# Performance work log

Hardware: AMD Instinct MI355X
Metric: run time of the kernel (lower is better)

Reference implementation:

```python
"""One inference step (prompt group + sample group, shared weights) of a hybrid decoder layer stack.

Layer (pre-RMSNorm, plain residual adds):
  x = x + 0.5 * SwiGLU_1(RMSNorm(x))                      # macaron half-step FFN
  h = RMSNorm(x); z = h @ w_in                            # ONE combined input projection
      columns of z partitioned into an mLSTM head group (4 heads, qk 128, v 128)
      and a GLA head group (4 heads, k 64, v 128)
  x = x + concat(mLSTM(z_mlstm), GLA(z_gla)) @ w_out     # ONE output projection
  x = x + CrossAttn(RMSNorm(x), memory K/V)              # 4 heads over 256 memory tokens
  x = x + 0.5 * SwiGLU_2(RMSNorm(x))
Final RMSNorm after the stack.

Inputs: x_prompt (BATCH, SEQ, D_MODEL) at positions 0..SEQ-1 with zero initial state;
        x_sample (DEC_BATCH, DEC_SEQ, D_MODEL) at positions PAST_LEN.. continuing carried state;
        mem_prompt (BATCH, 256, D_MODEL);
        cache_mem_k / cache_mem_v (DEPTH, DEC_BATCH, 256, 4, 256);
        state_mlstm_c (DEPTH, DEC_BATCH, 4, 128, 128)  stabilised matrix memory C[k, v];
        state_mlstm_n (DEPTH, DEC_BATCH, 4, 128)        stabilised normaliser;
        state_mlstm_m (DEPTH, DEC_BATCH, 4)             running-max stabiliser;
        state_gla_s   (DEPTH, DEC_BATCH, 4, 64, 128)   GLA state S[k, v];
        then the weights (per-layer weights carry a leading DEPTH axis).
Returns the tuple
  (y_prompt (BATCH, SEQ, D_MODEL), y_sample (DEC_BATCH, DEC_SEQ, D_MODEL),
   mem_k_prompt (DEPTH, BATCH, 256, 4, 256), mem_v_prompt (DEPTH, BATCH, 256, 4, 256),
   mlstm_c_prompt (DEPTH, BATCH, 4, 128, 128), mlstm_n_prompt (DEPTH, BATCH, 4, 128),
   mlstm_m_prompt (DEPTH, BATCH, 4), gla_s_prompt (DEPTH, BATCH, 4, 64, 128),
   mlstm_c_sample (DEPTH, DEC_BATCH, 4, 128, 128), mlstm_n_sample (DEPTH, DEC_BATCH, 4, 128),
   mlstm_m_sample (DEPTH, DEC_BATCH, 4), gla_s_sample (DEPTH, DEC_BATCH, 4, 64, 128)).
"""
import jax, jax.numpy as jnp
from jax import lax
import numpy as np

D_MODEL = 1024
BATCH = 8
SEQ = 2048
DEPTH = 1
DEC_BATCH = 128
DEC_SEQ = 4

ML_HEADS = 4
ML_DK = 128
ML_DV = 128
GLA_HEADS = 4
GLA_DK = 64
GLA_DV = 128
GLA_RANK = 16
GLA_TAU = 16.0
MIX_WIDTH = ML_HEADS * ML_DV + GLA_HEADS * GLA_DV
CHUNK = 64
N_MEM = 256
XA_HEADS = 4
XA_DH = D_MODEL // XA_HEADS
D_FF = 2816
EPS = 1e-6
IN_SIZES = (ML_HEADS * ML_DK, ML_HEADS * ML_DK, ML_HEADS * ML_DV, ML_HEADS, ML_HEADS, ML_HEADS * ML_DV,
            GLA_HEADS * GLA_DK, GLA_HEADS * GLA_DK, GLA_HEADS * GLA_DV, GLA_RANK, GLA_HEADS * GLA_DV)
D_IN = sum(IN_SIZES)


def _rmsnorm(x, g):
    xf = x.astype(jnp.float32)
    y = xf * lax.rsqrt(jnp.mean(xf * xf, axis=-1, keepdims=True) + EPS)
    return (y * g.astype(jnp.float32)).astype(x.dtype)


def _head_rmsnorm(h, g):
    hf = h.astype(jnp.float32)
    y = hf * lax.rsqrt(jnp.mean(hf * hf, axis=-1, keepdims=True) + EPS)
    return y * g.astype(jnp.float32).reshape(h.shape[-2:])


def _swiglu(x, wg, wu, wd):
    return (jax.nn.silu(x @ wg) * (x @ wu)) @ wd


def _chunk_len(T):
    return CHUNK if T % CHUNK == 0 else T


def _to_chunks(a, L):
    B, T = a.shape[:2]
    return jnp.moveaxis(a.reshape((B, T // L, L) + a.shape[2:]), 1, 0)


def _from_chunks(a):
    a = jnp.moveaxis(a, 0, 1)
    return a.reshape((a.shape[0], a.shape[1] * a.shape[2]) + a.shape[3:])


def _mlstm(q, k, v, i_pre, logf, C0, n0, m0):
    """Stabilised mLSTM, chunkwise-parallel and exactly equal to the per-token recurrence
    m_t = max(logf_t + m_{t-1}, i_t); C_t = e^{logf_t+m_{t-1}-m_t} C_{t-1} + e^{i_t-m_t} k_t v_t^T;
    n_t likewise; h_t = (q_t C_t) / max(|q_t . n_t|, e^{-m_t}).
    q,k (B,T,H,DK), v (B,T,H,DV), i_pre/logf (B,T,H); C0 (B,H,DK,DV), n0 (B,H,DK), m0 (B,H)."""
    L = _chunk_len(q.shape[1])
    mask = jnp.tril(jnp.ones((L, L), dtype=bool))[None, :, :, None]

    def step(carry, inp):
        C, n, m = carry
        qc, kc, vc, ic, fc = inp
        b = jnp.cumsum(fc, axis=1)
        a = b + m[:, None, :]
        Dm = jnp.where(mask, b[:, :, None, :] - b[:, None, :, :] + ic[:, None, :, :], -jnp.inf)
        mt = jnp.maximum(a, jnp.max(Dm, axis=2))
        w_inter = jnp.exp(a - mt)
        W = jnp.exp(Dm - mt[:, :, None, :])
        s = jnp.einsum('bthd,bshd->btsh', qc, kc) * W
        num = jnp.einsum('btsh,bshv->bthv', s, vc) + w_inter[..., None] * jnp.einsum('bthd,bhdv->bthv', qc, C)
        den = jnp.sum(s, axis=2) + w_inter * jnp.einsum('bthd,bhd->bth', qc, n)
        h = num / jnp.maximum(jnp.abs(den), jnp.exp(-mt))[..., None]
        wL = W[:, -1]
        iL = w_inter[:, -1]
        C_new = iL[..., None, None] * C + jnp.einsum('bsh,bshd,bshv->bhdv', wL, kc, vc)
        n_new = iL[..., None] * n + jnp.einsum('bsh,bshd->bhd', wL, kc)
        return (C_new, n_new, mt[:, -1]), h

    xs = (_to_chunks(q, L), _to_chunks(k, L), _to_chunks(v, L), _to_chunks(i_pre, L), _to_chunks(logf, L))
    init = (C0.astype(jnp.float32), n0.astype(jnp.float32), m0.astype(jnp.float32))
    (C, n, m), h = lax.scan(step, init, xs)
    return _from_chunks(h), C, n, m


def _gla(q, k, v, loga, S0):
    """Gated linear attention, chunked and exactly equal to S_t = diag(alpha_t) S_{t-1} + k_t^T v_t,
    o_t = q_t S_t. q,k,loga (B,T,H,DK), v (B,T,H,DV), S0 (B,H,DK,DV)."""
    L = _chunk_len(q.shape[1])
    mask = jnp.tril(jnp.ones((L, L), dtype=bool))[None, :, :, None, None]

    def step(S, inp):
        qc, kc, vc, lc = inp
        Bc = jnp.cumsum(lc, axis=1)
        o_inter = jnp.einsum('bthd,bhdv->bthv', qc * jnp.exp(Bc), S)
        decay = jnp.exp(jnp.where(mask, Bc[:, :, None] - Bc[:, None, :], -jnp.inf))
        A = jnp.einsum('bthd,bshd,btshd->btsh', qc, kc, decay)
        o = o_inter + jnp.einsum('btsh,bshv->bthv', A, vc)
        BL = Bc[:, -1]
        S_new = jnp.exp(BL)[..., None] * S + jnp.einsum('bshd,bshv->bhdv', kc * jnp.exp(BL[:, None] - Bc), vc)
        return S_new, o

    xs = (_to_chunks(q, L), _to_chunks(k, L), _to_chunks(v, L), _to_chunks(loga, L))
    S, o = lax.scan(step, S0.astype(jnp.float32), xs)
    return _from_chunks(o), S


def _layer(x, mem_k, mem_v, C0, n0, m0, S0, w):
    Bsz, T, _ = x.shape
    f32 = jnp.float32
    x = x + 0.5 * _swiglu(_rmsnorm(x, w['ffn1_norm_g']), w['ffn1_w_gate'], w['ffn1_w_up'], w['ffn1_w_down'])
    z = _rmsnorm(x, w['mix_norm_g']) @ w['w_in']
    mq, mk, mv, mi, mf, mo, gq, gk, gv, ga, gg = jnp.split(z, np.cumsum(IN_SIZES)[:-1].tolist(), axis=-1)
    mq = mq.reshape(Bsz, T, ML_HEADS, ML_DK).astype(f32)
    mk = mk.reshape(Bsz, T, ML_HEADS, ML_DK).astype(f32) * (ML_DK ** -0.5)
    mv = mv.reshape(Bsz, T, ML_HEADS, ML_DV).astype(f32)
    i_pre = (mi + w['mlstm_b_i']).astype(f32)
    logf = jax.nn.log_sigmoid((mf + w['mlstm_b_f']).astype(f32))
    h_ml, C, n, m = _mlstm(mq, mk, mv, i_pre, logf, C0, n0, m0)
    y_ml = jax.nn.sigmoid(mo.astype(f32)) * _head_rmsnorm(h_ml, w['mlstm_out_g']).reshape(Bsz, T, ML_HEADS * ML_DV)
    gq = gq.reshape(Bsz, T, GLA_HEADS, GLA_DK).astype(f32) * (GLA_DK ** -0.5)
    gk = gk.reshape(Bsz, T, GLA_HEADS, GLA_DK).astype(f32)
    gv = gv.reshape(Bsz, T, GLA_HEADS, GLA_DV).astype(f32)
    loga = jax.nn.log_sigmoid((ga @ w['gla_w_a2'] + w['gla_b_a']).astype(f32)) / GLA_TAU
    loga = loga.reshape(Bsz, T, GLA_HEADS, GLA_DK)
    h_gla, S = _gla(gq, gk, gv, loga, S0)
    y_gla = jax.nn.silu(gg.astype(f32)) * _head_rmsnorm(h_gla, w['gla_out_g']).reshape(Bsz, T, GLA_HEADS * GLA_DV)
    y_mix = jnp.concatenate([y_ml, y_gla], axis=-1).astype(x.dtype)
    x = x + y_mix @ w['w_out']
    q = (_rmsnorm(x, w['xattn_norm_g']) @ w['xattn_w_q']).reshape(Bsz, T, XA_HEADS, XA_DH)
    s = jnp.einsum('bthd,bmhd->bhtm', q.astype(f32), mem_k.astype(f32)) * (XA_DH ** -0.5)
    p = jax.nn.softmax(s, axis=-1)
    o = jnp.einsum('bhtm,bmhd->bthd', p, mem_v.astype(f32)).reshape(Bsz, T, D_MODEL).astype(x.dtype)
    x = x + o @ w['xattn_w_o']
    x = x + 0.5 * _swiglu(_rmsnorm(x, w['ffn2_norm_g']), w['ffn2_w_gate'], w['ffn2_w_up'], w['ffn2_w_down'])
    return x, C.astype(C0.dtype), n.astype(n0.dtype), m.astype(m0.dtype), S.astype(S0.dtype)


def setup_inputs(seed: int = 0) -> dict:
    key = jax.random.key(seed)
    ks = list(jax.random.split(key, 40))
    ctr = [0]

    def nrm(shape, scale=1.0):
        k = ks[ctr[0]]
        ctr[0] += 1
        return scale * jax.random.normal(k, shape, jnp.float32)

    def gain(n):
        return 1.0 + 0.02 * nrm((DEPTH, n))

    d = {}
    d['x_prompt'] = nrm((BATCH, SEQ, D_MODEL))
    d['x_sample'] = nrm((DEC_BATCH, DEC_SEQ, D_MODEL))
    d['mem_prompt'] = nrm((BATCH, N_MEM, D_MODEL))
    d['cache_mem_k'] = nrm((DEPTH, DEC_BATCH, N_MEM, XA_HEADS, XA_DH))
    d['cache_mem_v'] = nrm((DEPTH, DEC_BATCH, N_MEM, XA_HEADS, XA_DH))
    d['state_mlstm_c'] = nrm((DEPTH, DEC_BATCH, ML_HEADS, ML_DK, ML_DV), 0.3)
    d['state_mlstm_n'] = nrm((DEPTH, DEC_BATCH, ML_HEADS, ML_DK), 0.3)
    d['state_mlstm_m'] = nrm((DEPTH, DEC_BATCH, ML_HEADS))
    d['state_gla_s'] = nrm((DEPTH, DEC_BATCH, GLA_HEADS, GLA_DK, GLA_DV), 0.3)
    d['ffn1_norm_g'] = gain(D_MODEL)
    d['ffn1_w_gate'] = nrm((DEPTH, D_MODEL, D_FF), D_MODEL ** -0.5)
    d['ffn1_w_up'] = nrm((DEPTH, D_MODEL, D_FF), D_MODEL ** -0.5)
    d['ffn1_w_down'] = nrm((DEPTH, D_FF, D_MODEL), D_FF ** -0.5)
    d['mix_norm_g'] = gain(D_MODEL)
    d['w_in'] = nrm((DEPTH, D_MODEL, D_IN), D_MODEL ** -0.5)
    d['mlstm_b_i'] = nrm((DEPTH, ML_HEADS), 0.1)
    d['mlstm_b_f'] = jnp.linspace(3.0, 6.0, ML_HEADS, dtype=jnp.float32)[None, :] + nrm((DEPTH, ML_HEADS), 0.1)
    d['mlstm_out_g'] = gain(ML_HEADS * ML_DV)
    d['gla_w_a2'] = nrm((DEPTH, GLA_RANK, GLA_HEADS * GLA_DK), GLA_RANK ** -0.5)
    d['gla_b_a'] = nrm((DEPTH, GLA_HEADS * GLA_DK), 0.1)
    d['gla_out_g'] = gain(GLA_HEADS * GLA_DV)
    d['w_out'] = nrm((DEPTH, MIX_WIDTH, D_MODEL), MIX_WIDTH ** -0.5)
    d['xattn_norm_g'] = gain(D_MODEL)
    d['mem_norm_g'] = gain(D_MODEL)
    d['xattn_w_q'] = nrm((DEPTH, D_MODEL, D_MODEL), D_MODEL ** -0.5)
    d['xattn_w_k'] = nrm((DEPTH, D_MODEL, D_MODEL), D_MODEL ** -0.5)
    d['xattn_w_v'] = nrm((DEPTH, D_MODEL, D_MODEL), D_MODEL ** -0.5)
    d['xattn_w_o'] = nrm((DEPTH, D_MODEL, D_MODEL), D_MODEL ** -0.5)
    d['ffn2_norm_g'] = gain(D_MODEL)
    d['ffn2_w_gate'] = nrm((DEPTH, D_MODEL, D_FF), D_MODEL ** -0.5)
    d['ffn2_w_up'] = nrm((DEPTH, D_MODEL, D_FF), D_MODEL ** -0.5)
    d['ffn2_w_down'] = nrm((DEPTH, D_FF, D_MODEL), D_FF ** -0.5)
    d['final_norm_g'] = 1.0 + 0.02 * nrm((D_MODEL,))
    return d


def reference(x_prompt, x_sample, mem_prompt, cache_mem_k, cache_mem_v, state_mlstm_c, state_mlstm_n,
              state_mlstm_m, state_gla_s, ffn1_norm_g, ffn1_w_gate, ffn1_w_up, ffn1_w_down, mix_norm_g, w_in,
              mlstm_b_i, mlstm_b_f, mlstm_out_g, gla_w_a2, gla_b_a, gla_out_g, w_out, xattn_norm_g, mem_norm_g,
              xattn_w_q, xattn_w_k, xattn_w_v, xattn_w_o, ffn2_norm_g, ffn2_w_gate, ffn2_w_up, ffn2_w_down,
              final_norm_g):
    layer_w = dict(ffn1_norm_g=ffn1_norm_g, ffn1_w_gate=ffn1_w_gate, ffn1_w_up=ffn1_w_up, ffn1_w_down=ffn1_w_down,
                   mix_norm_g=mix_norm_g, w_in=w_in, mlstm_b_i=mlstm_b_i, mlstm_b_f=mlstm_b_f,
                   mlstm_out_g=mlstm_out_g, gla_w_a2=gla_w_a2, gla_b_a=gla_b_a, gla_out_g=gla_out_g, w_out=w_out,
                   xattn_norm_g=xattn_norm_g, mem_norm_g=mem_norm_g, xattn_w_q=xattn_w_q, xattn_w_k=xattn_w_k,
                   xattn_w_v=xattn_w_v, xattn_w_o=xattn_w_o, ffn2_norm_g=ffn2_norm_g, ffn2_w_gate=ffn2_w_gate,
                   ffn2_w_up=ffn2_w_up, ffn2_w_down=ffn2_w_down)
    Bp = x_prompt.shape[0]
    dt = x_prompt.dtype
    xp, xs = x_prompt, x_sample
    mk_l, mv_l, cp_l, np_l, mp_l, sp_l, cs_l, ns_l, ms_l, ss_l = [], [], [], [], [], [], [], [], [], []
    for l in range(DEPTH):
        w = {name: arr[l] for name, arr in layer_w.items()}
        mem_n = _rmsnorm(mem_prompt, w['mem_norm_g'])
        mem_k_p = (mem_n @ w['xattn_w_k']).reshape(Bp, N_MEM, XA_HEADS, XA_DH)
        mem_v_p = (mem_n @ w['xattn_w_v']).reshape(Bp, N_MEM, XA_HEADS, XA_DH)
        c0 = jnp.zeros((Bp, ML_HEADS, ML_DK, ML_DV), dt)
        n0 = jnp.zeros((Bp, ML_HEADS, ML_DK), dt)
        m0 = jnp.zeros((Bp, ML_HEADS), dt)
        s0 = jnp.zeros((Bp, GLA_HEADS, GLA_DK, GLA_DV), dt)
        xp, c_p, n_p, m_p, s_p = _layer(xp, mem_k_p, mem_v_p, c0, n0, m0, s0, w)
        xs, c_s, n_s, m_s, s_s = _layer(xs, cache_mem_k[l], cache_mem_v[l], state_mlstm_c[l], state_mlstm_n[l],
                                        state_mlstm_m[l], state_gla_s[l], w)
        mk_l.append(mem_k_p)
        mv_l.append(mem_v_p)
        cp_l.append(c_p)
        np_l.append(n_p)
        mp_l.append(m_p)
        sp_l.append(s_p)
        cs_l.append(c_s)
        ns_l.append(n_s)
        ms_l.append(m_s)
        ss_l.append(s_s)
    y_prompt = _rmsnorm(xp, final_norm_g)
    y_sample = _rmsnorm(xs, final_norm_g)
    return (y_prompt, y_sample, jnp.stack(mk_l), jnp.stack(mv_l), jnp.stack(cp_l), jnp.stack(np_l),
            jnp.stack(mp_l), jnp.stack(sp_l), jnp.stack(cs_l), jnp.stack(ns_l), jnp.stack(ms_l), jnp.stack(ss_l))
```

## Files before the change

kernel.hip:

```cpp
#include <hip/hip_runtime.h>
#include <cstdio>
#ifdef __HIPCC__
#define SHD __host__ __device__ __forceinline__
#else
#define SHD inline
#include <cmath>
#endif
namespace scf {
struct Dm { int D, B, T, SB, ST, MLH, DK, DV, GH, GDK, GDV, RANK, NMEM, XH, XDH, FF, DIN, pad; float eps, tau; };
SHD float log_sigmoidf(float x) { return x < 0.f ? x - log1pf(expf(x)) : -log1pf(expf(-x)); }
SHD float sigmoidf_(float x) { return 1.f / (1.f + expf(-x)); }
struct KRstd { const float* x; float* rs; int D; float eps;
  SHD void operator()(long r) const { const float* p = x + r * D; float s = 0.f; for (int k = 0; k < D; ++k) s += p[k] * p[k]; rs[r] = 1.f / sqrtf(s / D + eps); } };
struct KGemm { const float* A; const float* W; const float* g; const float* rs; const float* base; float* C; int K, N, ldc; float alpha;
  SHD void operator()(long i) const { const int n4 = N / 4; const long m = i / n4; const int n = (int)(i % n4) * 4; const float* a = A + m * K; const float* w = W + n;
    float c0 = 0.f, c1 = 0.f, c2 = 0.f, c3 = 0.f;
    for (int k = 0; k < K; ++k) { const float av = g ? a[k] * g[k] : a[k]; const float* wr = w + (long)k * N; c0 += av * wr[0]; c1 += av * wr[1]; c2 += av * wr[2]; c3 += av * wr[3]; }
    const float s = (rs ? rs[m] : 1.f) * alpha; float* o = C + m * ldc + n; const float* b = base ? base + m * ldc + n : nullptr;
    o[0] = (b ? b[0] : 0.f) + s * c0; o[1] = (b ? b[1] : 0.f) + s * c1; o[2] = (b ? b[2] : 0.f) + s * c2; o[3] = (b ? b[3] : 0.f) + s * c3; } };
struct KFfnUp { const float* A; const float* Wg; const float* Wu; const float* g; const float* rs; float* H; int K, N;
  SHD void operator()(long i) const { const int n2 = N / 2; const long m = i / n2; const int n = (int)(i % n2) * 2; const float* a = A + m * K;
    float g0 = 0.f, g1 = 0.f, u0 = 0.f, u1 = 0.f;
    for (int k = 0; k < K; ++k) { const float av = a[k] * g[k]; const float* wg = Wg + (long)k * N + n; const float* wu = Wu + (long)k * N + n; g0 += av * wg[0]; g1 += av * wg[1]; u0 += av * wu[0]; u1 += av * wu[1]; }
    const float s = rs[m]; g0 *= s; g1 *= s; u0 *= s; u1 *= s;
    H[m * N + n] = g0 * sigmoidf_(g0) * u0; H[m * N + n + 1] = g1 * sigmoidf_(g1) * u1; } };
struct ZOff { int mq, mk, mv, mi, mf, mo, gq, gk, gv, ga, gg; };
SHD ZOff zoff(const Dm& d) { ZOff o; int c = 0; o.mq = c; c += d.MLH * d.DK; o.mk = c; c += d.MLH * d.DK; o.mv = c; c += d.MLH * d.DV; o.mi = c; c += d.MLH; o.mf = c; c += d.MLH; o.mo = c; c += d.MLH * d.DV;
  o.gq = c; c += d.GH * d.GDK; o.gk = c; c += d.GH * d.GDK; o.gv = c; c += d.GH * d.GDV; o.ga = c; c += d.RANK; o.gg = c; return o; }
SHD void seq_info(const Dm& d, int s, long& row0, int& len, int& sb) { if (s < d.B) { row0 = (long)s * d.T; len = d.T; sb = -1; } else { sb = s - d.B; row0 = (long)d.B * d.T + (long)sb * d.ST; len = d.ST; } }
struct KMlGates { Dm d; const float* z; const float* b_i; const float* b_f; const float* m0s; float* FD; float* IW; float* MT; float* m_out_p; float* m_out_s;
  SHD void operator()(long i) const { const int h = (int)(i % d.MLH), s = (int)(i / d.MLH); long row0; int len, sb; seq_info(d, s, row0, len, sb); const ZOff zo = zoff(d);
    float m = sb >= 0 ? m0s[sb * d.MLH + h] : 0.f;
    for (int t = 0; t < len; ++t) { const long r = row0 + t; const float ip = z[r * d.DIN + zo.mi + h] + b_i[h]; const float lf = log_sigmoidf(z[r * d.DIN + zo.mf + h] + b_f[h]);
      const float mn = fmaxf(lf + m, ip); FD[r * d.MLH + h] = expf(lf + m - mn); IW[r * d.MLH + h] = expf(ip - mn); MT[r * d.MLH + h] = mn; m = mn; }
    if (sb >= 0) m_out_s[sb * d.MLH + h] = m; else m_out_p[s * d.MLH + h] = m; } };
struct KMlN { Dm d; const float* z; const float* n0s; const float* FD; const float* IW; float* PN; float* n_out_p; float* n_out_s;
  SHD void operator()(long i) const { const int dd = (int)(i % d.DK); const int h = (int)((i / d.DK) % d.MLH); const int s = (int)(i / ((long)d.DK * d.MLH)); long row0; int len, sb; seq_info(d, s, row0, len, sb); const ZOff zo = zoff(d);
    const float ks = 1.f / sqrtf((float)d.DK); float n = sb >= 0 ? n0s[((long)sb * d.MLH + h) * d.DK + dd] : 0.f;
    for (int t = 0; t < len; ++t) { const long r = row0 + t; const float k = z[r * d.DIN + zo.mk + h * d.DK + dd] * ks, q = z[r * d.DIN + zo.mq + h * d.DK + dd];
      n = FD[r * d.MLH + h] * n + IW[r * d.MLH + h] * k; PN[r * (d.MLH * d.DK) + h * d.DK + dd] = q * n; }
    if (sb >= 0) n_out_s[((long)sb * d.MLH + h) * d.DK + dd] = n; else n_out_p[((long)s * d.MLH + h) * d.DK + dd] = n; } };
template <int DKC> struct KMlC { Dm d; const float* z; const float* C0s; const float* FD; const float* IW; const float* MT; const float* PN; float* HR; long ldh; float* C_out_p; float* C_out_s;
  SHD void operator()(long i) const { const int v = (int)(i % d.DV); const int h = (int)((i / d.DV) % d.MLH); const int s = (int)(i / ((long)d.DV * d.MLH)); long row0; int len, sb; seq_info(d, s, row0, len, sb); const ZOff zo = zoff(d);
    const float ks = 1.f / sqrtf((float)DKC); float C[DKC];
#pragma unroll
    for (int dd = 0; dd < DKC; ++dd) C[dd] = sb >= 0 ? C0s[(((long)sb * d.MLH + h) * DKC + dd) * d.DV + v] : 0.f;
    for (int t = 0; t < len; ++t) { const long r = row0 + t; const float fd = FD[r * d.MLH + h], iwv = IW[r * d.MLH + h] * z[r * d.DIN + zo.mv + h * d.DV + v] * ks;
      const float* kp = z + r * d.DIN + zo.mk + h * DKC; const float* qp = z + r * d.DIN + zo.mq + h * DKC; const float* pn = PN + r * (d.MLH * DKC) + h * DKC; float num = 0.f, den = 0.f;
#pragma unroll
      for (int dd = 0; dd < DKC; ++dd) { C[dd] = fd * C[dd] + iwv * kp[dd]; num += qp[dd] * C[dd]; den += pn[dd]; }
      HR[r * ldh + h * d.DV + v] = num / fmaxf(fabsf(den), expf(-MT[r * d.MLH + h])); }
    float* Co = sb >= 0 ? C_out_s + (((long)sb * d.MLH + h) * DKC) * d.DV + v : C_out_p + (((long)s * d.MLH + h) * DKC) * d.DV + v;
#pragma unroll
    for (int dd = 0; dd < DKC; ++dd) Co[(long)dd * d.DV] = C[dd]; } };
struct KGlAlpha { Dm d; const float* z; const float* w_a2; const float* b_a; float* AL;
  SHD void operator()(long i) const { const int W = d.GH * d.GDK; const int c = (int)(i % W); const long r = i / W; const ZOff zo = zoff(d); float a = b_a[c];
    for (int j = 0; j < d.RANK; ++j) a += z[r * d.DIN + zo.ga + j] * w_a2[j * W + c];
    AL[r * W + c] = expf(log_sigmoidf(a) / d.tau); } };
template <int GDKC> struct KGlS { Dm d; const float* z; const float* S0s; const float* AL; float* HR; long ldh; float* S_out_p; float* S_out_s;
  SHD void operator()(long i) const { const int v = (int)(i % d.GDV); const int h = (int)((i / d.GDV) % d.GH); const int s = (int)(i / ((long)d.GDV * d.GH)); long row0; int len, sb; seq_info(d, s, row0, len, sb); const ZOff zo = zoff(d);
    const float qs = 1.f / sqrtf((float)GDKC); float S[GDKC];
#pragma unroll
    for (int dd = 0; dd < GDKC; ++dd) S[dd] = sb >= 0 ? S0s[(((long)sb * d.GH + h) * GDKC + dd) * d.GDV + v] : 0.f;
    for (int t = 0; t < len; ++t) { const long r = row0 + t; const float vv = z[r * d.DIN + zo.gv + h * d.GDV + v]; const float* kp = z + r * d.DIN + zo.gk + h * GDKC; const float* qp = z + r * d.DIN + zo.gq + h * GDKC; const float* al = AL + r * (d.GH * GDKC) + h * GDKC; float o = 0.f;
#pragma unroll
      for (int dd = 0; dd < GDKC; ++dd) { S[dd] = al[dd] * S[dd] + kp[dd] * vv; o += qp[dd] * S[dd]; }
      HR[r * ldh + d.MLH * d.DV + h * d.GDV + v] = o * qs; }
    float* So = sb >= 0 ? S_out_s + (((long)sb * d.GH + h) * GDKC) * d.GDV + v : S_out_p + (((long)s * d.GH + h) * GDKC) * d.GDV + v;
#pragma unroll
    for (int dd = 0; dd < GDKC; ++dd) So[(long)dd * d.GDV] = S[dd]; } };
struct KHeadNorm { Dm d; const float* z; const float* g_ml; const float* g_gla; float* Y; long ldy;
  SHD void operator()(long i) const { const int NH = d.MLH + d.GH; const int hh = (int)(i % NH); const long r = i / NH; const ZOff zo = zoff(d); const bool ml = hh < d.MLH; const int h = ml ? hh : hh - d.MLH; const int dv = ml ? d.DV : d.GDV;
    float* y = Y + r * ldy + (ml ? h * d.DV : d.MLH * d.DV + h * d.GDV); const float* gate = z + r * d.DIN + (ml ? zo.mo + h * d.DV : zo.gg + h * d.GDV); const float* g = ml ? g_ml + h * d.DV : g_gla + h * d.GDV;
    float s = 0.f; for (int v = 0; v < dv; ++v) s += y[v] * y[v]; const float rs = 1.f / sqrtf(s / dv + d.eps);
    for (int v = 0; v < dv; ++v) { const float gt = gate[v]; const float a = ml ? sigmoidf_(gt) : gt * sigmoidf_(gt); y[v] = a * y[v] * rs * g[v]; } } };
struct KScores { Dm d; const float* Q; const float* Kp; const float* Ks; float* S;
  SHD void operator()(long i) const { const int m = (int)(i % d.NMEM); const int h = (int)((i / d.NMEM) % d.XH); const long r = i / ((long)d.NMEM * d.XH); const long PR = (long)d.B * d.T;
    const float* kk = r < PR ? Kp + (((r / d.T) * d.NMEM + m) * d.XH + h) * d.XDH : Ks + ((((r - PR) / d.ST) * d.NMEM + m) * d.XH + h) * d.XDH; const float* q = Q + r * d.D + h * d.XDH;
    float s = 0.f; for (int k = 0; k < d.XDH; ++k) s += q[k] * kk[k]; S[i] = s / sqrtf((float)d.XDH); } };
struct KSoftStats { Dm d; const float* S; float* ST2;
  SHD void operator()(long i) const { const float* s = S + i * d.NMEM; float mx = s[0]; for (int m = 1; m < d.NMEM; ++m) mx = fmaxf(mx, s[m]); float sm = 0.f; for (int m = 0; m < d.NMEM; ++m) sm += expf(s[m] - mx); ST2[2 * i] = mx; ST2[2 * i + 1] = sm; } };
struct KPV { Dm d; const float* S; const float* ST2; const float* Vp; const float* Vs; float* O;
  SHD void operator()(long i) const { const int dd = (int)(i % d.XDH); const int h = (int)((i / d.XDH) % d.XH); const long r = i / ((long)d.XDH * d.XH); const long PR = (long)d.B * d.T; const long rh = r * d.XH + h;
    const float* s = S + rh * d.NMEM; const float mx = ST2[2 * rh], inv = 1.f / ST2[2 * rh + 1]; float o = 0.f;
    for (int m = 0; m < d.NMEM; ++m) { const float* vv = r < PR ? Vp + (((r / d.T) * d.NMEM + m) * d.XH + h) * d.XDH : Vs + ((((r - PR) / d.ST) * d.NMEM + m) * d.XH + h) * d.XDH; o += expf(s[m] - mx) * vv[dd]; }
    O[r * d.D + h * d.XDH + dd] = o * inv; } };
struct KFinal { const float* X; const float* rs; const float* g; float* Y; long D;
  SHD void operator()(long i) const { const long r = i / D; const int c = (int)(i % D); Y[i] = X[i] * rs[r] * g[c]; } };
}
namespace scf {
#ifdef __HIPCC__
template <class F> __global__ void __launch_bounds__(256) run_k(F f, long n) { for (long i = blockIdx.x * (long)blockDim.x + threadIdx.x; i < n; i += (long)gridDim.x * blockDim.x) f(i); }
template <class F> __global__ void __launch_bounds__(64) run_k64(F f, long n) { for (long i = blockIdx.x * (long)blockDim.x + threadIdx.x; i < n; i += (long)gridDim.x * blockDim.x) f(i); }
#define SCF_RUN(F, n) do { const long n_ = (n); long g_ = (n_ + 255) / 256; if (g_ > 65536) g_ = 65536; hipLaunchKernelGGL(run_k, dim3((unsigned)g_), dim3(256), 0, stream, F, n_); } while (0)
#define SCF_RUN64(F, n) do { const long n_ = (n); long g_ = (n_ + 63) / 64; hipLaunchKernelGGL(run_k64, dim3((unsigned)g_), dim3(64), 0, stream, F, n_); } while (0)
#define SCF_COPY(dst, src, nfloats) hipMemcpyAsync(dst, src, (size_t)(nfloats) * 4, hipMemcpyDeviceToDevice, stream)
#define SCF_STREAM_ARG , hipStream_t stream
#else

#define SCF_RUN(F, n) do { const long n_ = (n); for (long i_ = 0; i_ < n_; ++i_) F(i_); } while (0)
#define SCF_RUN64(F, n) SCF_RUN(F, n)
#define SCF_COPY(dst, src, nfloats) memcpy(dst, src, (size_t)(nfloats) * 4)
#define SCF_STREAM_ARG
#endif
struct OutOff { long yp, ys, mk, mv, cp, np, mp, sp, cs, ns, ms, ss, total; };
inline OutOff out_off(const Dm& d) { OutOff o; long c = 0; o.yp = c; c += (long)d.B * d.T * d.D; o.ys = c; c += (long)d.SB * d.ST * d.D; o.mk = c; c += (long)d.B * d.NMEM * d.D; o.mv = c; c += (long)d.B * d.NMEM * d.D;
  o.cp = c; c += (long)d.B * d.MLH * d.DK * d.DV; o.np = c; c += (long)d.B * d.MLH * d.DK; o.mp = c; c += (long)d.B * d.MLH; o.sp = c; c += (long)d.B * d.GH * d.GDK * d.GDV;
  o.cs = c; c += (long)d.SB * d.MLH * d.DK * d.DV; o.ns = c; c += (long)d.SB * d.MLH * d.DK; o.ms = c; c += (long)d.SB * d.MLH; o.ss = c; c += (long)d.SB * d.GH * d.GDK * d.GDV; o.total = c; return o; }
enum In { I_XP, I_XS, I_MEM, I_CK, I_CV, I_SC, I_SN, I_SM, I_SS, I_F1G, I_F1WG, I_F1WU, I_F1WD, I_MIXG, I_WIN, I_BI, I_BF, I_MLOG, I_WA2, I_BA, I_GLOG, I_WOUT, I_XG, I_MEMG, I_WQ, I_WK, I_WV, I_WO, I_F2G, I_F2WG, I_F2WU, I_F2WD, I_FING };
struct Scr { float *X, *RS, *BIG, *YM, *R4, *S, *FD, *IW, *MT, *ST2; };
inline Scr carve(const Dm& d, float* ws) { Scr s; const long M = (long)d.B * d.T + (long)d.SB * d.ST; long c = 0; auto al = [&](long n) { float* p = ws + c; c += (n + 63) / 64 * 64; return p; };
  s.X = al(M * d.D); s.RS = al(M > (long)d.B * d.NMEM ? M : (long)d.B * d.NMEM); const long big = d.FF > d.DIN ? d.FF : d.DIN; s.BIG = al(M * big); s.YM = al(M * d.D); s.R4 = al(M * d.D); s.S = al(M * d.XH * d.NMEM);
  s.FD = al(M * d.MLH); s.IW = al(M * d.MLH); s.MT = al(M * d.MLH); s.ST2 = al(M * d.XH * 2); return s; }
template <int DKC, int GDKC>
inline void run_mixer(const Dm& d, const float* const* in, float* out, const Scr& s, const float* z SCF_STREAM_ARG) {
  const long M = (long)d.B * d.T + (long)d.SB * d.ST; const OutOff oo = out_off(d); const int NS = d.B + d.SB;
  float* PN = s.R4; float* AL = s.R4;
  { KMlGates k{d, z, in[I_BI], in[I_BF], in[I_SM], s.FD, s.IW, s.MT, out + oo.mp, out + oo.ms}; SCF_RUN(k, (long)NS * d.MLH); }
  { KMlN k{d, z, in[I_SN], s.FD, s.IW, PN, out + oo.np, out + oo.ns}; SCF_RUN(k, (long)NS * d.MLH * d.DK); }
  { KMlC<DKC> k{d, z, in[I_SC], s.FD, s.IW, s.MT, PN, s.YM, d.D, out + oo.cp, out + oo.cs}; SCF_RUN64(k, (long)NS * d.MLH * d.DV); }
  { KGlAlpha k{d, z, in[I_WA2], in[I_BA], AL}; SCF_RUN(k, M * d.GH * d.GDK); }
  { KGlS<GDKC> k{d, z, in[I_SS], AL, s.YM, d.D, out + oo.sp, out + oo.ss}; SCF_RUN64(k, (long)NS * d.GH * d.GDV); }
  { KHeadNorm k{d, z, in[I_MLOG], in[I_GLOG], s.YM, d.D}; SCF_RUN(k, M * (d.MLH + d.GH)); }
}
template <int DKC, int GDKC>
inline void run_scaffold(const Dm& d, const float* const* in, float* out, float* ws SCF_STREAM_ARG) {
  const long M = (long)d.B * d.T + (long)d.SB * d.ST, PR = (long)d.B * d.T; const OutOff oo = out_off(d); const Scr s = carve(d, ws);
#ifdef __HIPCC__
#define SCF_S , stream
#else
#define SCF_S
#endif
  SCF_COPY(s.X, in[I_XP], PR * d.D); SCF_COPY(s.X + PR * d.D, in[I_XS], (M - PR) * d.D);
  { KRstd k{in[I_MEM], s.RS, d.D, d.eps}; SCF_RUN(k, (long)d.B * d.NMEM); }
  { KGemm k{in[I_MEM], in[I_WK], in[I_MEMG], s.RS, nullptr, out + oo.mk, d.D, d.D, d.D, 1.f}; SCF_RUN(k, (long)d.B * d.NMEM * d.D / 4); }
  { KGemm k{in[I_MEM], in[I_WV], in[I_MEMG], s.RS, nullptr, out + oo.mv, d.D, d.D, d.D, 1.f}; SCF_RUN(k, (long)d.B * d.NMEM * d.D / 4); }
  { KRstd k{s.X, s.RS, d.D, d.eps}; SCF_RUN(k, M); }
  { KFfnUp k{s.X, in[I_F1WG], in[I_F1WU], in[I_F1G], s.RS, s.BIG, d.D, d.FF}; SCF_RUN(k, M * d.FF / 2); }
  { KGemm k{s.BIG, in[I_F1WD], nullptr, nullptr, s.X, s.X, d.FF, d.D, d.D, 0.5f}; SCF_RUN(k, M * d.D / 4); }
  { KRstd k{s.X, s.RS, d.D, d.eps}; SCF_RUN(k, M); }
  { KGemm k{s.X, in[I_WIN], in[I_MIXG], s.RS, nullptr, s.BIG, d.D, d.DIN, d.DIN, 1.f}; SCF_RUN(k, M * d.DIN / 4); }
  run_mixer<DKC, GDKC>(d, in, out, s, s.BIG SCF_S);
  { KGemm k{s.YM, in[I_WOUT], nullptr, nullptr, s.X, s.X, d.D, d.D, d.D, 1.f}; SCF_RUN(k, M * d.D / 4); }
  { KRstd k{s.X, s.RS, d.D, d.eps}; SCF_RUN(k, M); }
  { KGemm k{s.X, in[I_WQ], in[I_XG], s.RS, nullptr, s.R4, d.D, d.D, d.D, 1.f}; SCF_RUN(k, M * d.D / 4); }
  { KScores k{d, s.R4, out + oo.mk, in[I_CK], s.S}; SCF_RUN(k, M * d.XH * d.NMEM); }
  { KSoftStats k{d, s.S, s.ST2}; SCF_RUN(k, M * d.XH); }
  { KPV k{d, s.S, s.ST2, out + oo.mv, in[I_CV], s.YM}; SCF_RUN(k, M * d.D); }
  { KGemm k{s.YM, in[I_WO], nullptr, nullptr, s.X, s.X, d.D, d.D, d.D, 1.f}; SCF_RUN(k, M * d.D / 4); }
  { KRstd k{s.X, s.RS, d.D, d.eps}; SCF_RUN(k, M); }
  { KFfnUp k{s.X, in[I_F2WG], in[I_F2WU], in[I_F2G], s.RS, s.BIG, d.D, d.FF}; SCF_RUN(k, M * d.FF / 2); }
  { KGemm k{s.BIG, in[I_F2WD], nullptr, nullptr, s.X, s.X, d.FF, d.D, d.D, 0.5f}; SCF_RUN(k, M * d.D / 4); }
  { KRstd k{s.X, s.RS, d.D, d.eps}; SCF_RUN(k, M); }
  { KFinal k{s.X, s.RS, in[I_FING], out + oo.yp, d.D}; SCF_RUN(k, M * d.D); }
}
}
static scf::Dm full_dims() { scf::Dm d{1024, 8, 2048, 128, 4, 4, 128, 128, 4, 64, 128, 16, 256, 4, 256, 2816, 3608, 0, 1e-6f, 16.f}; return d; }
extern "C" void kernel_launch(void* const* d_in, const int* in_sizes, int n_in, void* d_out, int out_size, void* d_ws, size_t ws_size, hipStream_t stream) {
  const scf::Dm d = full_dims();
  if (n_in != 33 || (long)out_size != scf::out_off(d).total) { fprintf(stderr, "kernel_launch: unexpected n_in %d / out_size %d\n", n_in, out_size); return; }
  if (ws_size < (size_t)540000000) { fprintf(stderr, "kernel_launch: ws_size %zu too small\n", ws_size); }
  const float* in[33]; for (int i = 0; i < 33; ++i) in[i] = (const float*)d_in[i];
  scf::run_scaffold<128, 64>(d, in, (float*)d_out, (float*)d_ws, stream);
}
```

Baseline: 138.1 ms.

## Rewrite layer pipeline with bf16 activations, fused residual-norm and reorganized projection layout

Replaces the scaffold with a new pipeline that stores activations (x, z, FFN hidden, Q, memory K, transposed V, mixer output) as bf16. It also replaces standalone RMSNorm passes with sum-of-squares buffers, fuses residual adds with bf16 copies, merges the K/V memory projections into one kernel, and folds the key/query scaling into the projection. The aim is to cut memory traffic in the naive per-thread GEMMs and recurrences. This costs precision in activations and mixer state inputs.

```diff
diff --git a/kernel.hip b/kernel.hip
--- a/kernel.hip
+++ b/kernel.hip
@@ -6,160 +6,200 @@
 #define SHD inline
 #include <cmath>
 #endif
-namespace scf {
+namespace nv {
+typedef unsigned short bf16_t;
+SHD float bf2f(bf16_t v) { union { unsigned u; float f; } x; x.u = (unsigned)v << 16; return x.f; }
+SHD bf16_t f2bf(float f) { union { unsigned u; float f; } x; x.f = f; return (bf16_t)((x.u + 0x7fffu + ((x.u >> 16) & 1u)) >> 16); }
 struct Dm { int D, B, T, SB, ST, MLH, DK, DV, GH, GDK, GDV, RANK, NMEM, XH, XDH, FF, DIN, pad; float eps, tau; };
+SHD long rows_of(const Dm& d) { return (long)d.B * d.T + (long)d.SB * d.ST; }
+constexpr int ZGP = 32, NSSQ = 16;
+struct Lay { int zq, zk, zv, zo, gq, gk, gv, gg, ZW, pad; };
+SHD Lay lay_of(const Dm& d) { Lay l; int c = 0; l.zq = c; c += d.MLH * d.DK; l.zk = c; c += d.MLH * d.DK; l.zv = c; c += d.MLH * d.DV; l.zo = c; c += d.MLH * d.DV; l.gq = c; c += d.GH * d.GDK; l.gk = c; c += d.GH * d.GDK; l.gv = c; c += d.GH * d.GDV; l.gg = c; c += d.GH * d.GDV; l.ZW = c; l.pad = 0; return l; }
+SHD void zmap(const Dm& d, int c, int& zc, int& gc, float& fold) { const Lay l = lay_of(d); zc = -1; gc = -1; fold = 1.f; int w;
+  w = d.MLH * d.DK; if (c < w) { zc = l.zq + c; return; } c -= w;
+  if (c < w) { zc = l.zk + c; fold = 1.f / sqrtf((float)d.DK); return; } c -= w;
+  w = d.MLH * d.DV; if (c < w) { zc = l.zv + c; return; } c -= w;
+  if (c < d.MLH) { gc = c; return; } c -= d.MLH;
+  if (c < d.MLH) { gc = d.MLH + c; return; } c -= d.MLH;
+  if (c < w) { zc = l.zo + c; return; } c -= w;
+  w = d.GH * d.GDK; if (c < w) { zc = l.gq + c; fold = 1.f / sqrtf((float)d.GDK); return; } c -= w;
+  if (c < w) { zc = l.gk + c; return; } c -= w;
+  w = d.GH * d.GDV; if (c < w) { zc = l.gv + c; return; } c -= w;
+  if (c < d.RANK) { gc = 2 * d.MLH + c; return; } c -= d.RANK;
+  zc = l.gg + c; }
+struct ZV { const bf16_t* Z; const float* ZG; Lay l; int pad0, pad1;
+  SHD float z(long r, int col) const { return bf2f(Z[r * l.ZW + col]); }
+  SHD float g(long r, int col) const { return ZG[r * ZGP + col]; } };
 SHD float log_sigmoidf(float x) { return x < 0.f ? x - log1pf(expf(x)) : -log1pf(expf(-x)); }
 SHD float sigmoidf_(float x) { return 1.f / (1.f + expf(-x)); }
-struct KRstd { const float* x; float* rs; int D; float eps;
-  SHD void operator()(long r) const { const float* p = x + r * D; float s = 0.f; for (int k = 0; k < D; ++k) s += p[k] * p[k]; rs[r] = 1.f / sqrtf(s / D + eps); } };
-struct KGemm { const float* A; const float* W; const float* g; const float* rs; const float* base; float* C; int K, N, ldc; float alpha;
-  SHD void operator()(long i) const { const int n4 = N / 4; const long m = i / n4; const int n = (int)(i % n4) * 4; const float* a = A + m * K; const float* w = W + n;
-    float c0 = 0.f, c1 = 0.f, c2 = 0.f, c3 = 0.f;
-    for (int k = 0; k < K; ++k) { const float av = g ? a[k] * g[k] : a[k]; const float* wr = w + (long)k * N; c0 += av * wr[0]; c1 += av * wr[1]; c2 += av * wr[2]; c3 += av * wr[3]; }
-    const float s = (rs ? rs[m] : 1.f) * alpha; float* o = C + m * ldc + n; const float* b = base ? base + m * ldc + n : nullptr;
-    o[0] = (b ? b[0] : 0.f) + s * c0; o[1] = (b ? b[1] : 0.f) + s * c1; o[2] = (b ? b[2] : 0.f) + s * c2; o[3] = (b ? b[3] : 0.f) + s * c3; } };
-struct KFfnUp { const float* A; const float* Wg; const float* Wu; const float* g; const float* rs; float* H; int K, N;
-  SHD void operator()(long i) const { const int n2 = N / 2; const long m = i / n2; const int n = (int)(i % n2) * 2; const float* a = A + m * K;
-    float g0 = 0.f, g1 = 0.f, u0 = 0.f, u1 = 0.f;
-    for (int k = 0; k < K; ++k) { const float av = a[k] * g[k]; const float* wg = Wg + (long)k * N + n; const float* wu = Wu + (long)k * N + n; g0 += av * wg[0]; g1 += av * wg[1]; u0 += av * wu[0]; u1 += av * wu[1]; }
-    const float s = rs[m]; g0 *= s; g1 *= s; u0 *= s; u1 *= s;
-    H[m * N + n] = g0 * sigmoidf_(g0) * u0; H[m * N + n + 1] = g1 * sigmoidf_(g1) * u1; } };
-struct ZOff { int mq, mk, mv, mi, mf, mo, gq, gk, gv, ga, gg; };
-SHD ZOff zoff(const Dm& d) { ZOff o; int c = 0; o.mq = c; c += d.MLH * d.DK; o.mk = c; c += d.MLH * d.DK; o.mv = c; c += d.MLH * d.DV; o.mi = c; c += d.MLH; o.mf = c; c += d.MLH; o.mo = c; c += d.MLH * d.DV;
-  o.gq = c; c += d.GH * d.GDK; o.gk = c; c += d.GH * d.GDK; o.gv = c; c += d.GH * d.GDV; o.ga = c; c += d.RANK; o.gg = c; return o; }
+SHD float rs_of(const float* SSQ, long r, int D, float eps) { float s = 0.f; for (int j = 0; j < NSSQ; ++j) s += SSQ[r * NSSQ + j]; return 1.f / sqrtf(s / D + eps); }
+struct NProX { const float* xp; const float* xs; bf16_t* XB; float* SSQ; long PR; int D, nssq;
+  SHD void operator()(long r) const { const float* p = r < PR ? xp + r * D : xs + (r - PR) * D; float s = 0.f; for (int k = 0; k < D; ++k) { s += p[k] * p[k]; XB[r * D + k] = f2bf(p[k]); }
+    SSQ[r * nssq] = s; for (int j = 1; j < nssq; ++j) SSQ[r * nssq + j] = 0.f; } };
+struct NSsq { const float* XF; float* SSQ; int D, pad;
+  SHD void operator()(long r) const { const float* p = XF + r * D; float s = 0.f; for (int k = 0; k < D; ++k) s += p[k] * p[k]; SSQ[r * NSSQ] = s; for (int j = 1; j < NSSQ; ++j) SSQ[r * NSSQ + j] = 0.f; } };
+struct NUp { const bf16_t* XB; const float* SSQ; const float* Wg; const float* Wu; const float* g; bf16_t* H; int K, N; float eps; int pad;
+  SHD void operator()(long i) const { const int n2 = N / 2; const long m = i / n2; const int n = (int)(i % n2) * 2; const bf16_t* a = XB + m * K; float g0 = 0.f, g1 = 0.f, u0 = 0.f, u1 = 0.f;
+    for (int k = 0; k < K; ++k) { const float av = bf2f(a[k]) * g[k]; const float* wg = Wg + (long)k * N + n; const float* wu = Wu + (long)k * N + n; g0 += av * wg[0]; g1 += av * wg[1]; u0 += av * wu[0]; u1 += av * wu[1]; }
+    const float s = rs_of(SSQ, m, K, eps); g0 *= s; g1 *= s; u0 *= s; u1 *= s; H[m * N + n] = f2bf(g0 * sigmoidf_(g0) * u0); H[m * N + n + 1] = f2bf(g1 * sigmoidf_(g1) * u1); } };
+struct NKV { Dm d; const bf16_t* MEMB; const float* MSSQ; const float* Wk; const float* Wv; const float* g; float* outk; float* outv; bf16_t* KB; bf16_t* VT;
+  SHD void operator()(long i) const { const int n4 = 2 * d.D / 4; const long r = i / n4; const int n = (int)(i % n4) * 4; const bool isv = n >= d.D; const int nn = isv ? n - d.D : n; const float* W = (isv ? Wv : Wk) + nn; const bf16_t* a = MEMB + r * d.D;
+    float c[4] = {0.f, 0.f, 0.f, 0.f}; for (int k = 0; k < d.D; ++k) { const float av = bf2f(a[k]) * g[k]; const float* wr = W + (long)k * d.D; c[0] += av * wr[0]; c[1] += av * wr[1]; c[2] += av * wr[2]; c[3] += av * wr[3]; }
+    const float s = 1.f / sqrtf(MSSQ[r] / d.D + d.eps); const long b = r / d.NMEM; const int m = (int)(r % d.NMEM);
+    for (int j = 0; j < 4; ++j) { const float v = c[j] * s; const int col = nn + j; if (!isv) { outk[r * d.D + col] = v; KB[r * d.D + col] = f2bf(v); } else { outv[r * d.D + col] = v; const int h = col / d.XDH, dd = col % d.XDH; VT[((b * d.XH + h) * d.XDH + dd) * d.NMEM + m] = f2bf(v); } } } };
+struct NResid { const bf16_t* A; const float* W; const float* xp; const float* xs; float* XF; bf16_t* XB; long PR; int K, N; float alpha; int first;
+  SHD void operator()(long i) const { const int n4 = N / 4; const long m = i / n4; const int n = (int)(i % n4) * 4; const bf16_t* a = A + m * K; const float* w = W + n; float c0 = 0.f, c1 = 0.f, c2 = 0.f, c3 = 0.f;
+    for (int k = 0; k < K; ++k) { const float av = bf2f(a[k]); const float* wr = w + (long)k * N; c0 += av * wr[0]; c1 += av * wr[1]; c2 += av * wr[2]; c3 += av * wr[3]; }
+    const float* b = first ? (m < PR ? xp + m * N + n : xs + (m - PR) * N + n) : XF + m * N + n; float o0 = b[0] + alpha * c0, o1 = b[1] + alpha * c1, o2 = b[2] + alpha * c2, o3 = b[3] + alpha * c3;
+    float* o = XF + m * N + n; o[0] = o0; o[1] = o1; o[2] = o2; o[3] = o3; bf16_t* ob = XB + m * N + n; ob[0] = f2bf(o0); ob[1] = f2bf(o1); ob[2] = f2bf(o2); ob[3] = f2bf(o3); } };
+struct NZ { Dm d; const bf16_t* XB; const float* SSQ; const float* W; const float* g; bf16_t* Z; float* ZG;
+  SHD void operator()(long i) const { const long m = i / d.DIN; const int c = (int)(i % d.DIN); const bf16_t* a = XB + m * d.D; float acc = 0.f; for (int k = 0; k < d.D; ++k) acc += bf2f(a[k]) * g[k] * W[(long)k * d.DIN + c];
+    acc *= rs_of(SSQ, m, d.D, d.eps); int zc, gc; float fold; zmap(d, c, zc, gc, fold); const Lay l = lay_of(d); if (zc >= 0) Z[m * l.ZW + zc] = f2bf(acc * fold); else ZG[m * ZGP + gc] = acc; } };
+struct NZGpad { Dm d; float* ZG; SHD void operator()(long i) const { const long m = i / ZGP; const int c = (int)(i % ZGP); if (c >= 2 * d.MLH + d.RANK) ZG[m * ZGP + c] = 0.f; } };
+struct NQ { Dm d; const bf16_t* XB; const float* SSQ; const float* W; const float* g; bf16_t* Q;
+  SHD void operator()(long i) const { const int n4 = d.D / 4; const long m = i / n4; const int n = (int)(i % n4) * 4; const bf16_t* a = XB + m * d.D; float c[4] = {0.f, 0.f, 0.f, 0.f};
+    for (int k = 0; k < d.D; ++k) { const float av = bf2f(a[k]) * g[k]; const float* wr = W + (long)k * d.D + n; c[0] += av * wr[0]; c[1] += av * wr[1]; c[2] += av * wr[2]; c[3] += av * wr[3]; }
+    const float s = rs_of(SSQ, m, d.D, d.eps) / sqrtf((float)d.XDH); for (int j = 0; j < 4; ++j) Q[m * d.D + n + j] = f2bf(c[j] * s); } };
 SHD void seq_info(const Dm& d, int s, long& row0, int& len, int& sb) { if (s < d.B) { row0 = (long)s * d.T; len = d.T; sb = -1; } else { sb = s - d.B; row0 = (long)d.B * d.T + (long)sb * d.ST; len = d.ST; } }
-struct KMlGates { Dm d; const float* z; const float* b_i; const float* b_f; const float* m0s; float* FD; float* IW; float* MT; float* m_out_p; float* m_out_s;
-  SHD void operator()(long i) const { const int h = (int)(i % d.MLH), s = (int)(i / d.MLH); long row0; int len, sb; seq_info(d, s, row0, len, sb); const ZOff zo = zoff(d);
-    float m = sb >= 0 ? m0s[sb * d.MLH + h] : 0.f;
-    for (int t = 0; t < len; ++t) { const long r = row0 + t; const float ip = z[r * d.DIN + zo.mi + h] + b_i[h]; const float lf = log_sigmoidf(z[r * d.DIN + zo.mf + h] + b_f[h]);
-      const float mn = fmaxf(lf + m, ip); FD[r * d.MLH + h] = expf(lf + m - mn); IW[r * d.MLH + h] = expf(ip - mn); MT[r * d.MLH + h] = mn; m = mn; }
+struct NMlGates { Dm d; ZV zv; const float* b_i; const float* b_f; const float* m0s; float* FD; float* IW; float* MT; float* m_out_p; float* m_out_s;
+  SHD void operator()(long i) const { const int h = (int)(i % d.MLH), s = (int)(i / d.MLH); long row0; int len, sb; seq_info(d, s, row0, len, sb); float m = sb >= 0 ? m0s[sb * d.MLH + h] : 0.f;
+    for (int t = 0; t < len; ++t) { const long r = row0 + t; const float ip = zv.g(r, h) + b_i[h]; const float lf = log_sigmoidf(zv.g(r, d.MLH + h) + b_f[h]); const float mn = fmaxf(lf + m, ip);
+      FD[r * d.MLH + h] = expf(lf + m - mn); IW[r * d.MLH + h] = expf(ip - mn); MT[r * d.MLH + h] = mn; m = mn; }
     if (sb >= 0) m_out_s[sb * d.MLH + h] = m; else m_out_p[s * d.MLH + h] = m; } };
-struct KMlN { Dm d; const float* z; const float* n0s; const float* FD; const float* IW; float* PN; float* n_out_p; float* n_out_s;
-  SHD void operator()(long i) const { const int dd = (int)(i % d.DK); const int h = (int)((i / d.DK) % d.MLH); const int s = (int)(i / ((long)d.DK * d.MLH)); long row0; int len, sb; seq_info(d, s, row0, len, sb); const ZOff zo = zoff(d);
-    const float ks = 1.f / sqrtf((float)d.DK); float n = sb >= 0 ? n0s[((long)sb * d.MLH + h) * d.DK + dd] : 0.f;
-    for (int t = 0; t < len; ++t) { const long r = row0 + t; const float k = z[r * d.DIN + zo.mk + h * d.DK + dd] * ks, q = z[r * d.DIN + zo.mq + h * d.DK + dd];
-      n = FD[r * d.MLH + h] * n + IW[r * d.MLH + h] * k; PN[r * (d.MLH * d.DK) + h * d.DK + dd] = q * n; }
+struct NMlN { Dm d; ZV zv; const float* n0s; const float* FD; const float* IW; float* PN; float* n_out_p; float* n_out_s;
+  SHD void operator()(long i) const { const int dd = (int)(i % d.DK); const int h = (int)((i / d.DK) % d.MLH); const int s = (int)(i / ((long)d.DK * d.MLH)); long row0; int len, sb; seq_info(d, s, row0, len, sb);
+    float n = sb >= 0 ? n0s[((long)sb * d.MLH + h) * d.DK + dd] : 0.f;
+    for (int t = 0; t < len; ++t) { const long r = row0 + t; const float k = zv.z(r, zv.l.zk + h * d.DK + dd), q = zv.z(r, zv.l.zq + h * d.DK + dd); n = FD[r * d.MLH + h] * n + IW[r * d.MLH + h] * k; PN[r * (d.MLH * d.DK) + h * d.DK + dd] = q * n; }
     if (sb >= 0) n_out_s[((long)sb * d.MLH + h) * d.DK + dd] = n; else n_out_p[((long)s * d.MLH + h) * d.DK + dd] = n; } };
-template <int DKC> struct KMlC { Dm d; const float* z; const float* C0s; const float* FD; const float* IW; const float* MT; const float* PN; float* HR; long ldh; float* C_out_p; float* C_out_s;
-  SHD void operator()(long i) const { const int v = (int)(i % d.DV); const int h = (int)((i / d.DV) % d.MLH); const int s = (int)(i / ((long)d.DV * d.MLH)); long row0; int len, sb; seq_info(d, s, row0, len, sb); const ZOff zo = zoff(d);
-    const float ks = 1.f / sqrtf((float)DKC); float C[DKC];
+template <int DKC> struct NMlC { Dm d; ZV zv; const float* C0s; const float* FD; const float* IW; const float* MT; const float* PN; float* HR; float* C_out_p; float* C_out_s;
+  SHD void operator()(long i) const { const int v = (int)(i % d.DV); const int h = (int)((i / d.DV) % d.MLH); const int s = (int)(i / ((long)d.DV * d.MLH)); long row0; int len, sb; seq_info(d, s, row0, len, sb); float C[DKC];
 #pragma unroll
     for (int dd = 0; dd < DKC; ++dd) C[dd] = sb >= 0 ? C0s[(((long)sb * d.MLH + h) * DKC + dd) * d.DV + v] : 0.f;
-    for (int t = 0; t < len; ++t) { const long r = row0 + t; const float fd = FD[r * d.MLH + h], iwv = IW[r * d.MLH + h] * z[r * d.DIN + zo.mv + h * d.DV + v] * ks;
-      const float* kp = z + r * d.DIN + zo.mk + h * DKC; const float* qp = z + r * d.DIN + zo.mq + h * DKC; const float* pn = PN + r * (d.MLH * DKC) + h * DKC; float num = 0.f, den = 0.f;
-#pragma unroll
-      for (int dd = 0; dd < DKC; ++dd) { C[dd] = fd * C[dd] + iwv * kp[dd]; num += qp[dd] * C[dd]; den += pn[dd]; }
-      HR[r * ldh + h * d.DV + v] = num / fmaxf(fabsf(den), expf(-MT[r * d.MLH + h])); }
+    for (int t = 0; t < len; ++t) { const long r = row0 + t; const float fd = FD[r * d.MLH + h], iwv = IW[r * d.MLH + h] * zv.z(r, zv.l.zv + h * d.DV + v);
+      const bf16_t* kp = zv.Z + r * zv.l.ZW + zv.l.zk + h * DKC; const bf16_t* qp = zv.Z + r * zv.l.ZW + zv.l.zq + h * DKC; const float* pn = PN + r * (d.MLH * DKC) + h * DKC; float num = 0.f, den = 0.f;
+#pragma unroll
+      for (int dd = 0; dd < DKC; ++dd) { C[dd] = fd * C[dd] + iwv * bf2f(kp[dd]); num += bf2f(qp[dd]) * C[dd]; den += pn[dd]; }
+      HR[r * d.D + h * d.DV + v] = num / fmaxf(fabsf(den), expf(-MT[r * d.MLH + h])); }
     float* Co = sb >= 0 ? C_out_s + (((long)sb * d.MLH + h) * DKC) * d.DV + v : C_out_p + (((long)s * d.MLH + h) * DKC) * d.DV + v;
 #pragma unroll
     for (int dd = 0; dd < DKC; ++dd) Co[(long)dd * d.DV] = C[dd]; } };
-struct KGlAlpha { Dm d; const float* z; const float* w_a2; const float* b_a; float* AL;
-  SHD void operator()(long i) const { const int W = d.GH * d.GDK; const int c = (int)(i % W); const long r = i / W; const ZOff zo = zoff(d); float a = b_a[c];
-    for (int j = 0; j < d.RANK; ++j) a += z[r * d.DIN + zo.ga + j] * w_a2[j * W + c];
-    AL[r * W + c] = expf(log_sigmoidf(a) / d.tau); } };
-template <int GDKC> struct KGlS { Dm d; const float* z; const float* S0s; const float* AL; float* HR; long ldh; float* S_out_p; float* S_out_s;
-  SHD void operator()(long i) const { const int v = (int)(i % d.GDV); const int h = (int)((i / d.GDV) % d.GH); const int s = (int)(i / ((long)d.GDV * d.GH)); long row0; int len, sb; seq_info(d, s, row0, len, sb); const ZOff zo = zoff(d);
-    const float qs = 1.f / sqrtf((float)GDKC); float S[GDKC];
+struct NGlAlpha { Dm d; ZV zv; const float* w_a2; const float* b_a; float* AL;
+  SHD void operator()(long i) const { const int W = d.GH * d.GDK; const int c = (int)(i % W); const long r = i / W; float a = b_a[c]; for (int j = 0; j < d.RANK; ++j) a += zv.g(r, 2 * d.MLH + j) * w_a2[j * W + c]; AL[r * W + c] = expf(log_sigmoidf(a) / d.tau); } };
+template <int GDKC> struct NGlS { Dm d; ZV zv; const float* S0s; const float* AL; float* HR; float* S_out_p; float* S_out_s;
+  SHD void operator()(long i) const { const int v = (int)(i % d.GDV); const int h = (int)((i / d.GDV) % d.GH); const int s = (int)(i / ((long)d.GDV * d.GH)); long row0; int len, sb; seq_info(d, s, row0, len, sb); float S[GDKC];
 #pragma unroll
     for (int dd = 0; dd < GDKC; ++dd) S[dd] = sb >= 0 ? S0s[(((long)sb * d.GH + h) * GDKC + dd) * d.GDV + v] : 0.f;
-    for (int t = 0; t < len; ++t) { const long r = row0 + t; const float vv = z[r * d.DIN + zo.gv + h * d.GDV + v]; const float* kp = z + r * d.DIN + zo.gk + h * GDKC; const float* qp = z + r * d.DIN + zo.gq + h * GDKC; const float* al = AL + r * (d.GH * GDKC) + h * GDKC; float o = 0.f;
-#pragma unroll
-      for (int dd = 0; dd < GDKC; ++dd) { S[dd] = al[dd] * S[dd] + kp[dd] * vv; o += qp[dd] * S[dd]; }
-      HR[r * ldh + d.MLH * d.DV + h * d.GDV + v] = o * qs; }
+    for (int t = 0; t < len; ++t) { const long r = row0 + t; const float vv = zv.z(r, zv.l.gv + h * d.GDV + v); const bf16_t* kp = zv.Z + r * zv.l.ZW + zv.l.gk + h * GDKC; const bf16_t* qp = zv.Z + r * zv.l.ZW + zv.l.gq + h * GDKC; const float* al = AL + r * (d.GH * GDKC) + h * GDKC; float o = 0.f;
+#pragma unroll
+      for (int dd = 0; dd < GDKC; ++dd) { S[dd] = al[dd] * S[dd] + bf2f(kp[dd]) * vv; o += bf2f(qp[dd]) * S[dd]; }
+      HR[r * d.D + d.MLH * d.DV + h * d.GDV + v] = o; }
     float* So = sb >= 0 ? S_out_s + (((long)sb * d.GH + h) * GDKC) * d.GDV + v : S_out_p + (((long)s * d.GH + h) * GDKC) * d.GDV + v;
 #pragma unroll
     for (int dd = 0; dd < GDKC; ++dd) So[(long)dd * d.GDV] = S[dd]; } };
-struct KHeadNorm { Dm d; const float* z; const float* g_ml; const float* g_gla; float* Y; long ldy;
-  SHD void operator()(long i) const { const int NH = d.MLH + d.GH; const int hh = (int)(i % NH); const long r = i / NH; const ZOff zo = zoff(d); const bool ml = hh < d.MLH; const int h = ml ? hh : hh - d.MLH; const int dv = ml ? d.DV : d.GDV;
-    float* y = Y + r * ldy + (ml ? h * d.DV : d.MLH * d.DV + h * d.GDV); const float* gate = z + r * d.DIN + (ml ? zo.mo + h * d.DV : zo.gg + h * d.GDV); const float* g = ml ? g_ml + h * d.DV : g_gla + h * d.GDV;
+struct NHeadNorm { Dm d; ZV zv; const float* g_ml; const float* g_gla; const float* HR; bf16_t* Y;
+  SHD void operator()(long i) const { const int NH = d.MLH + d.GH; const int hh = (int)(i % NH); const long r = i / NH; const bool ml = hh < d.MLH; const int h = ml ? hh : hh - d.MLH; const int dv = ml ? d.DV : d.GDV;
+    const int yo = ml ? h * d.DV : d.MLH * d.DV + h * d.GDV; const int go = ml ? zv.l.zo + h * d.DV : zv.l.gg + h * d.GDV; const float* g = ml ? g_ml + h * d.DV : g_gla + h * d.GDV; const float* y = HR + r * d.D + yo;
     float s = 0.f; for (int v = 0; v < dv; ++v) s += y[v] * y[v]; const float rs = 1.f / sqrtf(s / dv + d.eps);
-    for (int v = 0; v < dv; ++v) { const float gt = gate[v]; const float a = ml ? sigmoidf_(gt) : gt * sigmoidf_(gt); y[v] = a * y[v] * rs * g[v]; } } };
-struct KScores { Dm d; const float* Q; const float* Kp; const float* Ks; float* S;
-  SHD void operator()(long i) const { const int m = (int)(i % d.NMEM); const int h = (int)((i / d.NMEM) % d.XH); const long r = i / ((long)d.NMEM * d.XH); const long PR = (long)d.B * d.T;
-    const float* kk = r < PR ? Kp + (((r / d.T) * d.NMEM + m) * d.XH + h) * d.XDH : Ks + ((((r - PR) / d.ST) * d.NMEM + m) * d.XH + h) * d.XDH; const float* q = Q + r * d.D + h * d.XDH;
-    float s = 0.f; for (int k = 0; k < d.XDH; ++k) s += q[k] * kk[k]; S[i] = s / sqrtf((float)d.XDH); } };
-struct KSoftStats { Dm d; const float* S; float* ST2;
+    for (int v = 0; v < dv; ++v) { const float gt = zv.z(r, go + v); const float a = ml ? sigmoidf_(gt) : gt * sigmoidf_(gt); Y[r * d.D + yo + v] = f2bf(a * y[v] * rs * g[v]); } } };
+struct NScores { Dm d; const bf16_t* Q; const bf16_t* KB; const float* Ks; float* S;
+  SHD void operator()(long i) const { const int m = (int)(i % d.NMEM); const int h = (int)((i / d.NMEM) % d.XH); const long r = i / ((long)d.NMEM * d.XH); const long PR = (long)d.B * d.T; const bf16_t* q = Q + r * d.D + h * d.XDH; float s = 0.f;
+    if (r < PR) { const bf16_t* kk = KB + ((r / d.T) * d.NMEM + m) * d.D + h * d.XDH; for (int k = 0; k < d.XDH; ++k) s += bf2f(q[k]) * bf2f(kk[k]); }
+    else { const float* kk = Ks + ((((r - PR) / d.ST) * d.NMEM + m) * d.XH + h) * d.XDH; for (int k = 0; k < d.XDH; ++k) s += bf2f(q[k]) * kk[k]; }
+    S[i] = s; } };
+struct NSoftStats { Dm d; const float* S; float* ST2;
   SHD void operator()(long i) const { const float* s = S + i * d.NMEM; float mx = s[0]; for (int m = 1; m < d.NMEM; ++m) mx = fmaxf(mx, s[m]); float sm = 0.f; for (int m = 0; m < d.NMEM; ++m) sm += expf(s[m] - mx); ST2[2 * i] = mx; ST2[2 * i + 1] = sm; } };
-struct KPV { Dm d; const float* S; const float* ST2; const float* Vp; const float* Vs; float* O;
+struct NPV { Dm d; const float* S; const float* ST2; const bf16_t* VT; const float* Vs; bf16_t* O;
   SHD void operator()(long i) const { const int dd = (int)(i % d.XDH); const int h = (int)((i / d.XDH) % d.XH); const long r = i / ((long)d.XDH * d.XH); const long PR = (long)d.B * d.T; const long rh = r * d.XH + h;
     const float* s = S + rh * d.NMEM; const float mx = ST2[2 * rh], inv = 1.f / ST2[2 * rh + 1]; float o = 0.f;
-    for (int m = 0; m < d.NMEM; ++m) { const float* vv = r < PR ? Vp + (((r / d.T) * d.NMEM + m) * d.XH + h) * d.XDH : Vs + ((((r - PR) / d.ST) * d.NMEM + m) * d.XH + h) * d.XDH; o += expf(s[m] - mx) * vv[dd]; }
-    O[r * d.D + h * d.XDH + dd] = o * inv; } };
-struct KFinal { const float* X; const float* rs; const float* g; float* Y; long D;
-  SHD void operator()(long i) const { const long r = i / D; const int c = (int)(i % D); Y[i] = X[i] * rs[r] * g[c]; } };
-}
-namespace scf {
+    if (r < PR) { const bf16_t* vt = VT + (((r / d.T) * d.XH + h) * d.XDH + dd) * d.NMEM; for (int m = 0; m < d.NMEM; ++m) o += expf(s[m] - mx) * bf2f(vt[m]); }
+    else { for (int m = 0; m < d.NMEM; ++m) o += expf(s[m] - mx) * Vs[((((r - PR) / d.ST) * d.NMEM + m) * d.XH + h) * d.XDH + dd]; }
+    O[r * d.D + h * d.XDH + dd] = f2bf(o * inv); } };
+struct NFinal { const float* XF; const float* SSQ; const float* g; float* Y; int D; float eps;
+  SHD void operator()(long i) const { const long r = i / D; const int c = (int)(i % D); Y[i] = XF[i] * rs_of(SSQ, r, D, eps) * g[c]; } };
+}
+namespace nv {
+struct Ws {
+  size_t ctl, wgu1, wd1, win, wout, wq, wkv, wo, wgu2, wd2, ssq, mssq, memb, kb, vt, xb, xf, zg, r1, r2, ymix, total;
+  size_t q, o, hr, pn, al, fd, iw, mt, s, st2;
+  size_t cloc, nloc, mloc, sloc, gdec, cst, nst, mst, sst;
+};
+constexpr int WIN_NPAD = 256;
+inline Ws carve_ws(const Dm& d) { Ws w{}; const size_t M = (size_t)rows_of(d); size_t c = 0; auto al = [&](size_t bytes) { const size_t p = c; c += (bytes + 255) / 256 * 256; return p; };
+  const Lay l = lay_of(d); const size_t D = d.D, FF = d.FF; const size_t winN = ((size_t)l.ZW + ZGP + WIN_NPAD - 1) / WIN_NPAD * WIN_NPAD;
+  w.ctl = al(1 << 20); w.wgu1 = al(2 * FF * D * 2); w.wd1 = al(D * FF * 2); w.win = al(winN * D * 2); w.wout = al(D * D * 2); w.wq = al(D * D * 2); w.wkv = al(2 * D * D * 2); w.wo = al(D * D * 2); w.wgu2 = al(2 * FF * D * 2); w.wd2 = al(D * FF * 2);
+  w.ssq = al(M * NSSQ * 4); w.mssq = al((size_t)d.B * d.NMEM * 4); w.memb = al((size_t)d.B * d.NMEM * D * 2); w.kb = al((size_t)d.B * d.NMEM * D * 2); w.vt = al((size_t)d.B * d.NMEM * D * 2);
+  w.xb = al(M * D * 2); w.xf = al(M * D * 4); w.zg = al(M * ZGP * 4);
+  size_t r1 = M * FF * 2; if (M * l.ZW * 2 > r1) r1 = M * l.ZW * 2; if (2 * M * D * 2 + 256 > r1) r1 = 2 * M * D * 2 + 256; w.r1 = al(r1); w.q = w.r1; w.o = w.r1 + (M * D * 2 + 255) / 256 * 256;
+  const size_t NCH = (size_t)d.B * (d.T / 64 > 0 ? d.T / 64 : 1);
+  const size_t r2s = c; w.r2 = c;
+  w.cloc = al(NCH * d.MLH * d.DK * d.DV * 4); w.sloc = al(NCH * d.GH * d.GDK * d.GDV * 4); w.cst = al(NCH * d.MLH * d.DK * d.DV * 2); w.sst = al(NCH * d.GH * d.GDK * d.GDV * 2);
+  w.nloc = al(NCH * d.MLH * d.DK * 4); w.mloc = al(NCH * d.MLH * 2 * 4); w.gdec = al(NCH * d.GH * d.GDK * 4); w.nst = al(NCH * d.MLH * d.DK * 4); w.mst = al(NCH * d.MLH * 4);
+  const size_t opt_end = c;
+  c = r2s; w.hr = al(M * D * 4); w.pn = al(M * d.MLH * d.DK * 4); w.al = al(M * d.GH * d.GDK * 4); w.fd = al(M * d.MLH * 4); w.iw = al(M * d.MLH * 4); w.mt = al(M * d.MLH * 4); const size_t nv1_end = c;
+  c = r2s; w.s = al(M * d.XH * d.NMEM * 4); w.st2 = al(M * d.XH * 2 * 4); const size_t nv2_end = c;
+  c = opt_end > nv1_end ? opt_end : nv1_end; if (nv2_end > c) c = nv2_end;
+  w.ymix = al(M * D * 2); w.total = c; return w; }
 #ifdef __HIPCC__
 template <class F> __global__ void __launch_bounds__(256) run_k(F f, long n) { for (long i = blockIdx.x * (long)blockDim.x + threadIdx.x; i < n; i += (long)gridDim.x * blockDim.x) f(i); }
 template <class F> __global__ void __launch_bounds__(64) run_k64(F f, long n) { for (long i = blockIdx.x * (long)blockDim.x + threadIdx.x; i < n; i += (long)gridDim.x * blockDim.x) f(i); }
-#define SCF_RUN(F, n) do { const long n_ = (n); long g_ = (n_ + 255) / 256; if (g_ > 65536) g_ = 65536; hipLaunchKernelGGL(run_k, dim3((unsigned)g_), dim3(256), 0, stream, F, n_); } while (0)
-#define SCF_RUN64(F, n) do { const long n_ = (n); long g_ = (n_ + 63) / 64; hipLaunchKernelGGL(run_k64, dim3((unsigned)g_), dim3(64), 0, stream, F, n_); } while (0)
-#define SCF_COPY(dst, src, nfloats) hipMemcpyAsync(dst, src, (size_t)(nfloats) * 4, hipMemcpyDeviceToDevice, stream)
-#define SCF_STREAM_ARG , hipStream_t stream
+#define NV_RUN(F, n) do { const long n_ = (n); long g_ = (n_ + 255) / 256; if (g_ > 65536) g_ = 65536; hipLaunchKernelGGL(nv::run_k, dim3((unsigned)g_), dim3(256), 0, stream, F, n_); } while (0)
+#define NV_RUN64(F, n) do { const long n_ = (n); long g_ = (n_ + 63) / 64; hipLaunchKernelGGL(nv::run_k64, dim3((unsigned)g_), dim3(64), 0, stream, F, n_); } while (0)
+#define NV_STREAM_ARG , hipStream_t stream
+#define NV_S , stream
 #else
-
-#define SCF_RUN(F, n) do { const long n_ = (n); for (long i_ = 0; i_ < n_; ++i_) F(i_); } while (0)
-#define SCF_RUN64(F, n) SCF_RUN(F, n)
-#define SCF_COPY(dst, src, nfloats) memcpy(dst, src, (size_t)(nfloats) * 4)
-#define SCF_STREAM_ARG
+#define NV_RUN(F, n) do { const long n_ = (n); for (long i_ = 0; i_ < n_; ++i_) F(i_); } while (0)
+#define NV_RUN64(F, n) NV_RUN(F, n)
+#define NV_STREAM_ARG
+#define NV_S
 #endif
 struct OutOff { long yp, ys, mk, mv, cp, np, mp, sp, cs, ns, ms, ss, total; };
 inline OutOff out_off(const Dm& d) { OutOff o; long c = 0; o.yp = c; c += (long)d.B * d.T * d.D; o.ys = c; c += (long)d.SB * d.ST * d.D; o.mk = c; c += (long)d.B * d.NMEM * d.D; o.mv = c; c += (long)d.B * d.NMEM * d.D;
   o.cp = c; c += (long)d.B * d.MLH * d.DK * d.DV; o.np = c; c += (long)d.B * d.MLH * d.DK; o.mp = c; c += (long)d.B * d.MLH; o.sp = c; c += (long)d.B * d.GH * d.GDK * d.GDV;
   o.cs = c; c += (long)d.SB * d.MLH * d.DK * d.DV; o.ns = c; c += (long)d.SB * d.MLH * d.DK; o.ms = c; c += (long)d.SB * d.MLH; o.ss = c; c += (long)d.SB * d.GH * d.GDK * d.GDV; o.total = c; return o; }
 enum In { I_XP, I_XS, I_MEM, I_CK, I_CV, I_SC, I_SN, I_SM, I_SS, I_F1G, I_F1WG, I_F1WU, I_F1WD, I_MIXG, I_WIN, I_BI, I_BF, I_MLOG, I_WA2, I_BA, I_GLOG, I_WOUT, I_XG, I_MEMG, I_WQ, I_WK, I_WV, I_WO, I_F2G, I_F2WG, I_F2WU, I_F2WD, I_FING };
-struct Scr { float *X, *RS, *BIG, *YM, *R4, *S, *FD, *IW, *MT, *ST2; };
-inline Scr carve(const Dm& d, float* ws) { Scr s; const long M = (long)d.B * d.T + (long)d.SB * d.ST; long c = 0; auto al = [&](long n) { float* p = ws + c; c += (n + 63) / 64 * 64; return p; };
-  s.X = al(M * d.D); s.RS = al(M > (long)d.B * d.NMEM ? M : (long)d.B * d.NMEM); const long big = d.FF > d.DIN ? d.FF : d.DIN; s.BIG = al(M * big); s.YM = al(M * d.D); s.R4 = al(M * d.D); s.S = al(M * d.XH * d.NMEM);
-  s.FD = al(M * d.MLH); s.IW = al(M * d.MLH); s.MT = al(M * d.MLH); s.ST2 = al(M * d.XH * 2); return s; }
-template <int DKC, int GDKC>
-inline void run_mixer(const Dm& d, const float* const* in, float* out, const Scr& s, const float* z SCF_STREAM_ARG) {
-  const long M = (long)d.B * d.T + (long)d.SB * d.ST; const OutOff oo = out_off(d); const int NS = d.B + d.SB;
-  float* PN = s.R4; float* AL = s.R4;
-  { KMlGates k{d, z, in[I_BI], in[I_BF], in[I_SM], s.FD, s.IW, s.MT, out + oo.mp, out + oo.ms}; SCF_RUN(k, (long)NS * d.MLH); }
-  { KMlN k{d, z, in[I_SN], s.FD, s.IW, PN, out + oo.np, out + oo.ns}; SCF_RUN(k, (long)NS * d.MLH * d.DK); }
-  { KMlC<DKC> k{d, z, in[I_SC], s.FD, s.IW, s.MT, PN, s.YM, d.D, out + oo.cp, out + oo.cs}; SCF_RUN64(k, (long)NS * d.MLH * d.DV); }
-  { KGlAlpha k{d, z, in[I_WA2], in[I_BA], AL}; SCF_RUN(k, M * d.GH * d.GDK); }
-  { KGlS<GDKC> k{d, z, in[I_SS], AL, s.YM, d.D, out + oo.sp, out + oo.ss}; SCF_RUN64(k, (long)NS * d.GH * d.GDV); }
-  { KHeadNorm k{d, z, in[I_MLOG], in[I_GLOG], s.YM, d.D}; SCF_RUN(k, M * (d.MLH + d.GH)); }
-}
-template <int DKC, int GDKC>
-inline void run_scaffold(const Dm& d, const float* const* in, float* out, float* ws SCF_STREAM_ARG) {
-  const long M = (long)d.B * d.T + (long)d.SB * d.ST, PR = (long)d.B * d.T; const OutOff oo = out_off(d); const Scr s = carve(d, ws);
-#ifdef __HIPCC__
-#define SCF_S , stream
-#else
-#define SCF_S
-#endif
-  SCF_COPY(s.X, in[I_XP], PR * d.D); SCF_COPY(s.X + PR * d.D, in[I_XS], (M - PR) * d.D);
-  { KRstd k{in[I_MEM], s.RS, d.D, d.eps}; SCF_RUN(k, (long)d.B * d.NMEM); }
-  { KGemm k{in[I_MEM], in[I_WK], in[I_MEMG], s.RS, nullptr, out + oo.mk, d.D, d.D, d.D, 1.f}; SCF_RUN(k, (long)d.B * d.NMEM * d.D / 4); }
-  { KGemm k{in[I_MEM], in[I_WV], in[I_MEMG], s.RS, nullptr, out + oo.mv, d.D, d.D, d.D, 1.f}; SCF_RUN(k, (long)d.B * d.NMEM * d.D / 4); }
-  { KRstd k{s.X, s.RS, d.D, d.eps}; SCF_RUN(k, M); }
-  { KFfnUp k{s.X, in[I_F1WG], in[I_F1WU], in[I_F1G], s.RS, s.BIG, d.D, d.FF}; SCF_RUN(k, M * d.FF / 2); }
-  { KGemm k{s.BIG, in[I_F1WD], nullptr, nullptr, s.X, s.X, d.FF, d.D, d.D, 0.5f}; SCF_RUN(k, M * d.D / 4); }
-  { KRstd k{s.X, s.RS, d.D, d.eps}; SCF_RUN(k, M); }
-  { KGemm k{s.X, in[I_WIN], in[I_MIXG], s.RS, nullptr, s.BIG, d.D, d.DIN, d.DIN, 1.f}; SCF_RUN(k, M * d.DIN / 4); }
-  run_mixer<DKC, GDKC>(d, in, out, s, s.BIG SCF_S);
-  { KGemm k{s.YM, in[I_WOUT], nullptr, nullptr, s.X, s.X, d.D, d.D, d.D, 1.f}; SCF_RUN(k, M * d.D / 4); }
-  { KRstd k{s.X, s.RS, d.D, d.eps}; SCF_RUN(k, M); }
-  { KGemm k{s.X, in[I_WQ], in[I_XG], s.RS, nullptr, s.R4, d.D, d.D, d.D, 1.f}; SCF_RUN(k, M * d.D / 4); }
-  { KScores k{d, s.R4, out + oo.mk, in[I_CK], s.S}; SCF_RUN(k, M * d.XH * d.NMEM); }
-  { KSoftStats k{d, s.S, s.ST2}; SCF_RUN(k, M * d.XH); }
-  { KPV k{d, s.S, s.ST2, out + oo.mv, in[I_CV], s.YM}; SCF_RUN(k, M * d.D); }
-  { KGemm k{s.YM, in[I_WO], nullptr, nullptr, s.X, s.X, d.D, d.D, d.D, 1.f}; SCF_RUN(k, M * d.D / 4); }
-  { KRstd k{s.X, s.RS, d.D, d.eps}; SCF_RUN(k, M); }
-  { KFfnUp k{s.X, in[I_F2WG], in[I_F2WU], in[I_F2G], s.RS, s.BIG, d.D, d.FF}; SCF_RUN(k, M * d.FF / 2); }
-  { KGemm k{s.BIG, in[I_F2WD], nullptr, nullptr, s.X, s.X, d.FF, d.D, d.D, 0.5f}; SCF_RUN(k, M * d.D / 4); }
-  { KRstd k{s.X, s.RS, d.D, d.eps}; SCF_RUN(k, M); }
-  { KFinal k{s.X, s.RS, in[I_FING], out + oo.yp, d.D}; SCF_RUN(k, M * d.D); }
-}
-}
-static scf::Dm full_dims() { scf::Dm d{1024, 8, 2048, 128, 4, 4, 128, 128, 4, 64, 128, 16, 256, 4, 256, 2816, 3608, 0, 1e-6f, 16.f}; return d; }
+struct Ctx { Dm d; Ws w; OutOff oo; const float* const* in; float* out; unsigned char* ws;
+  template <class T> T* p(size_t off) const { return (T*)(ws + off); } };
+inline void nv_p0_rows(const Ctx& c NV_STREAM_ARG) { const Dm& d = c.d; const long M = rows_of(d), PR = (long)d.B * d.T;
+  { NProX k{c.in[I_XP], c.in[I_XS], c.p<bf16_t>(c.w.xb), c.p<float>(c.w.ssq), PR, d.D, NSSQ}; NV_RUN(k, M); }
+  { NProX k{c.in[I_MEM], c.in[I_MEM], c.p<bf16_t>(c.w.memb), c.p<float>(c.w.mssq), (long)d.B * d.NMEM, d.D, 1}; NV_RUN(k, (long)d.B * d.NMEM); } }
+inline void nv_kv(const Ctx& c NV_STREAM_ARG) { const Dm& d = c.d; NKV k{d, c.p<bf16_t>(c.w.memb), c.p<float>(c.w.mssq), c.in[I_WK], c.in[I_WV], c.in[I_MEMG], c.out + c.oo.mk, c.out + c.oo.mv, c.p<bf16_t>(c.w.kb), c.p<bf16_t>(c.w.vt)}; NV_RUN(k, (long)d.B * d.NMEM * 2 * d.D / 4); }
+inline void nv_up(const Ctx& c, int which NV_STREAM_ARG) { const Dm& d = c.d; NUp k{c.p<bf16_t>(c.w.xb), c.p<float>(c.w.ssq), c.in[which ? I_F2WG : I_F1WG], c.in[which ? I_F2WU : I_F1WU], c.in[which ? I_F2G : I_F1G], c.p<bf16_t>(c.w.r1), d.D, d.FF, d.eps, 0}; NV_RUN(k, rows_of(d) * d.FF / 2); }
+inline void nv_resid(const Ctx& c, size_t a_off, int K, const float* W, float alpha, int first NV_STREAM_ARG) { const Dm& d = c.d; const long M = rows_of(d);
+  { NResid k{c.p<bf16_t>(a_off), W, c.in[I_XP], c.in[I_XS], c.p<float>(c.w.xf), c.p<bf16_t>(c.w.xb), (long)d.B * d.T, K, d.D, alpha, first}; NV_RUN(k, M * d.D / 4); }
+  { NSsq k{c.p<float>(c.w.xf), c.p<float>(c.w.ssq), d.D, 0}; NV_RUN(k, M); } }
+inline void nv_win(const Ctx& c NV_STREAM_ARG) { const Dm& d = c.d; const long M = rows_of(d);
+  { NZ k{d, c.p<bf16_t>(c.w.xb), c.p<float>(c.w.ssq), c.in[I_WIN], c.in[I_MIXG], c.p<bf16_t>(c.w.r1), c.p<float>(c.w.zg)}; NV_RUN(k, M * d.DIN); }
+  { NZGpad k{d, c.p<float>(c.w.zg)}; NV_RUN(k, M * ZGP); } }
+template <int DKC, int GDKC> inline void nv_mixer(const Ctx& c NV_STREAM_ARG) { const Dm& d = c.d; const long M = rows_of(d); const int NS = d.B + d.SB; const ZV zv{c.p<bf16_t>(c.w.r1), c.p<float>(c.w.zg), lay_of(d), 0, 0};
+  float *FD = c.p<float>(c.w.fd), *IW = c.p<float>(c.w.iw), *MT = c.p<float>(c.w.mt), *PN = c.p<float>(c.w.pn), *AL = c.p<float>(c.w.al), *HR = c.p<float>(c.w.hr);
+  { NMlGates k{d, zv, c.in[I_BI], c.in[I_BF], c.in[I_SM], FD, IW, MT, c.out + c.oo.mp, c.out + c.oo.ms}; NV_RUN(k, (long)NS * d.MLH); }
+  { NMlN k{d, zv, c.in[I_SN], FD, IW, PN, c.out + c.oo.np, c.out + c.oo.ns}; NV_RUN(k, (long)NS * d.MLH * d.DK); }
+  { NMlC<DKC> k{d, zv, c.in[I_SC], FD, IW, MT, PN, HR, c.out + c.oo.cp, c.out + c.oo.cs}; NV_RUN64(k, (long)NS * d.MLH * d.DV); }
+  { NGlAlpha k{d, zv, c.in[I_WA2], c.in[I_BA], AL}; NV_RUN(k, M * d.GH * d.GDK); }
+  { NGlS<GDKC> k{d, zv, c.in[I_SS], AL, HR, c.out + c.oo.sp, c.out + c.oo.ss}; NV_RUN64(k, (long)NS * d.GH * d.GDV); }
+  { NHeadNorm k{d, zv, c.in[I_MLOG], c.in[I_GLOG], HR, c.p<bf16_t>(c.w.ymix)}; NV_RUN(k, M * (d.MLH + d.GH)); } }
+inline void nv_q(const Ctx& c NV_STREAM_ARG) { const Dm& d = c.d; NQ k{d, c.p<bf16_t>(c.w.xb), c.p<float>(c.w.ssq), c.in[I_WQ], c.in[I_XG], c.p<bf16_t>(c.w.q)}; NV_RUN(k, rows_of(d) * d.D / 4); }
+inline void nv_attn(const Ctx& c NV_STREAM_ARG) { const Dm& d = c.d; const long M = rows_of(d);
+  { NScores k{d, c.p<bf16_t>(c.w.q), c.p<bf16_t>(c.w.kb), c.in[I_CK], c.p<float>(c.w.s)}; NV_RUN(k, M * d.XH * d.NMEM); }
+  { NSoftStats k{d, c.p<float>(c.w.s), c.p<float>(c.w.st2)}; NV_RUN(k, M * d.XH); }
+  { NPV k{d, c.p<float>(c.w.s), c.p<float>(c.w.st2), c.p<bf16_t>(c.w.vt), c.in[I_CV], c.p<bf16_t>(c.w.o)}; NV_RUN(k, M * d.D); } }
+inline void nv_final(const Ctx& c NV_STREAM_ARG) { const Dm& d = c.d; NFinal k{c.p<float>(c.w.xf), c.p<float>(c.w.ssq), c.in[I_FING], c.out + c.oo.yp, d.D, d.eps}; NV_RUN(k, rows_of(d) * d.D); }
+template <int DKC, int GDKC> inline void run_naive(const Ctx& c NV_STREAM_ARG) {
+  nv_p0_rows(c NV_S); nv_kv(c NV_S);
+  nv_up(c, 0 NV_S); nv_resid(c, c.w.r1, c.d.FF, c.in[I_F1WD], 0.5f, 1 NV_S);
+  nv_win(c NV_S); nv_mixer<DKC, GDKC>(c NV_S);
+  nv_resid(c, c.w.ymix, c.d.D, c.in[I_WOUT], 1.f, 0 NV_S);
+  nv_q(c NV_S); nv_attn(c NV_S); nv_resid(c, c.w.o, c.d.D, c.in[I_WO], 1.f, 0 NV_S);
+  nv_up(c, 1 NV_S); nv_resid(c, c.w.r1, c.d.FF, c.in[I_F2WD], 0.5f, 0 NV_S);
+  nv_final(c NV_S);
+}
+}
+static nv::Dm full_dims() { nv::Dm d{1024, 8, 2048, 128, 4, 4, 128, 128, 4, 64, 128, 16, 256, 4, 256, 2816, 3608, 0, 1e-6f, 16.f}; return d; }
 extern "C" void kernel_launch(void* const* d_in, const int* in_sizes, int n_in, void* d_out, int out_size, void* d_ws, size_t ws_size, hipStream_t stream) {
-  const scf::Dm d = full_dims();
-  if (n_in != 33 || (long)out_size != scf::out_off(d).total) { fprintf(stderr, "kernel_launch: unexpected n_in %d / out_size %d\n", n_in, out_size); return; }
-  if (ws_size < (size_t)540000000) { fprintf(stderr, "kernel_launch: ws_size %zu too small\n", ws_size); }
-  const float* in[33]; for (int i = 0; i < 33; ++i) in[i] = (const float*)d_in[i];
-  scf::run_scaffold<128, 64>(d, in, (float*)d_out, (float*)d_ws, stream);
-}
+  const nv::Dm d = full_dims();
+  static const float* in[33];
+  nv::Ctx c{d, nv::carve_ws(d), nv::out_off(d), in, (float*)d_out, (unsigned char*)d_ws};
+  if (n_in != 33 || (long)out_size != c.oo.total || ws_size < c.w.total) { fprintf(stderr, "kernel_launch: unexpected n_in %d / out_size %d / ws %zu\n", n_in, out_size, ws_size); return; }
+  for (int i = 0; i < 33; ++i) in[i] = (const float*)d_in[i];
+  nv::run_naive<128, 64>(c, stream);
+}
```

After: 157.4 ms. +14.0%, slower.
